# Kernel tuning notes

Measured on AMD Instinct MI355X. Metric: run time of the kernel, lower is better.

## Reference

```python
"""Two layers of a hybrid decoder trunk with parallel head groups (Hymba-style).

Inputs:
  x         (BATCH, SEQ, D_MODEL)  residual stream
  p         (DEPTH, BATCH, SEQ, PLE_DIM) per-layer input embeddings
  positions (BATCH, SEQ) int32 token positions (used for rotary angles)
  plus per-layer weights stacked along a leading DEPTH axis.
Output: (BATCH, SEQ, D_MODEL).

Per layer (sandwich RMSNorm around every sub-layer):
  h += 1/2 * post(SwiGLU_a(pre(h)))
  h +=       post(W_out [ norm(MLA heads) ; norm(dilated-window heads) ])
  h += 1/2 * post(SwiGLU_b(pre(h)))
  h +=       post((p[i] W_ple) * sigmoid(pre(h) W_gate))
"""
import jax, jax.numpy as jnp
from jax import lax

D_MODEL = 1024
BATCH = 4
SEQ = 8192
DEPTH = 2

PLE_DIM = 256
D_MIX = D_MODEL
MLA_HEADS = 8
MLA_NOPE = 64
MLA_ROPE = 32
MLA_V = 64
Q_LORA = 256
KV_LORA = 128
DIL_HEADS = 8
DIL_HEAD_DIM = 64
DIL_CONFIGS = ((128, 1), (512, 4), (2048, 16))
D_FF = 2816
MACARON = 0.5
ROPE_THETA = 10000.0
EPS = 1e-6
Q_BLOCK = 128
NEG = -1e30
N_NORMS = 8

MLA_WIDTH = MLA_HEADS * MLA_V
DIL_WIDTH = DIL_HEADS * DIL_HEAD_DIM
N_IN = Q_LORA + KV_LORA + MLA_ROPE + 3 * DIL_WIDTH


def rmsnorm(x, g):
    xf = x.astype(jnp.float32)
    y = xf * lax.rsqrt(jnp.mean(xf * xf, axis=-1, keepdims=True) + EPS)
    return (y * g.astype(jnp.float32)).astype(x.dtype)


def rope_tables(positions, dim, dtype):
    inv = ROPE_THETA ** (-jnp.arange(0, dim, 2, dtype=jnp.float32) / dim)
    ang = positions.astype(jnp.float32)[..., None] * inv
    return jnp.cos(ang)[:, :, None, :].astype(dtype), jnp.sin(ang)[:, :, None, :].astype(dtype)


def apply_rope(x, cos, sin):
    x1, x2 = jnp.split(x, 2, axis=-1)
    return jnp.concatenate([x1 * cos - x2 * sin, x2 * cos + x1 * sin], axis=-1)


def swiglu(x, w_gate, w_up, w_down):
    return (jax.nn.silu(x @ w_gate) * (x @ w_up)) @ w_down


def mla_attention(q_nope, q_rope, k_nope, k_rope, v):
    """Causal MLA attention swept over 128-query blocks.
    q_nope (B,S,H,NOPE), q_rope (B,S,H,ROPE), k_nope (B,S,H,NOPE), k_rope (B,S,ROPE), v (B,S,H,V)."""
    B, S, H, _ = q_nope.shape
    nb = S // Q_BLOCK
    scale = (MLA_NOPE + MLA_ROPE) ** -0.5
    key_pos = jnp.arange(S)

    def block(n):
        start = n * Q_BLOCK
        qn = lax.dynamic_slice_in_dim(q_nope, start, Q_BLOCK, axis=1)
        qr = lax.dynamic_slice_in_dim(q_rope, start, Q_BLOCK, axis=1)
        s = (jnp.einsum('bqhd,bkhd->bhqk', qn, k_nope)
             + jnp.einsum('bqhd,bkd->bhqk', qr, k_rope)).astype(jnp.float32) * scale
        q_pos = start + jnp.arange(Q_BLOCK)
        causal = key_pos[None, :] <= q_pos[:, None]
        s = jnp.where(causal[None, None], s, NEG)
        w = jax.nn.softmax(s, axis=-1).astype(v.dtype)
        return jnp.einsum('bhqk,bkhd->bqhd', w, v)

    out = lax.map(block, jnp.arange(nb))
    return out.transpose(1, 0, 2, 3, 4).reshape(B, S, H * v.shape[-1])


def dilated_branch(q, k, v, window, dilation):
    """Causal dilated sliding window: query t attends to t, t-d, ..., t-window.
    Keys are gathered by stride: each residue class mod d becomes a contiguous
    subsequence on which a banded window of window//d (+self) is applied.
    Returns output (B,S,H,dh) and log softmax denominator (B,S,H) in float32."""
    B, S, H, dh = q.shape
    L = S // dilation
    w_sub = window // dilation
    nb = -(-L // Q_BLOCK)
    Lp = nb * Q_BLOCK

    def to_sub(t):
        t = t.reshape(B, L, dilation, H, dh).transpose(0, 2, 1, 3, 4).reshape(B * dilation, L, H, dh)
        t = jnp.pad(t, ((0, 0), (0, Lp - L), (0, 0), (0, 0)))
        return t.reshape(B * dilation, nb, Q_BLOCK, H, dh)

    def with_prev(t):
        prev = jnp.pad(t, ((0, 0), (1, 0), (0, 0), (0, 0), (0, 0)))[:, :-1]
        return jnp.concatenate([prev, t], axis=2)

    qs, ks, vs = to_sub(q), to_sub(k), to_sub(v)
    kk, vv = with_prev(ks), with_prev(vs)
    s = jnp.einsum('gnqhd,gnkhd->gnhqk', qs, kk).astype(jnp.float32) * (dh ** -0.5)
    qi = jnp.arange(Q_BLOCK)[:, None]
    ki = jnp.arange(2 * Q_BLOCK)[None, :]
    dist = qi + Q_BLOCK - ki
    key_sub = jnp.arange(nb)[:, None, None] * Q_BLOCK + ki[None] - Q_BLOCK
    valid = (dist >= 0)[None] & (dist <= w_sub)[None] & (key_sub >= 0)
    s = jnp.where(valid[None, :, None], s, NEG)
    m = jnp.max(s, axis=-1, keepdims=True)
    e = jnp.exp(s - m)
    den = jnp.sum(e, axis=-1, keepdims=True)
    lse = (m + jnp.log(den))[..., 0]
    o = jnp.einsum('gnhqk,gnkhd->gnqhd', (e / den).astype(v.dtype), vv)
    o = (o.reshape(B * dilation, Lp, H, dh)[:, :L]
         .reshape(B, dilation, L, H, dh).transpose(0, 2, 1, 3, 4).reshape(B, S, H, dh))
    lse = (lse.transpose(0, 1, 3, 2).reshape(B * dilation, Lp, H)[:, :L]
           .reshape(B, dilation, L, H).transpose(0, 2, 1, 3).reshape(B, S, H))
    return o, lse


def dilated_attention(q, k, v):
    outs, lses = [], []
    for window, dilation in DIL_CONFIGS:
        o, l = dilated_branch(q, k, v, window, dilation)
        outs.append(o)
        lses.append(l)
    wts = jax.nn.softmax(jnp.stack(lses, axis=0), axis=0).astype(q.dtype)
    return jnp.einsum('kbsh,kbshd->bshd', wts, jnp.stack(outs, axis=0))


def hybrid_mixer(h, cos_m, sin_m, cos_d, sin_d, w_in, q_norm, w_q_up, kv_norm, w_kv_up, grp_gain, w_out):
    B, S, _ = h.shape
    z = h @ w_in
    c0 = Q_LORA
    c1 = c0 + KV_LORA
    c2 = c1 + MLA_ROPE
    q_lat, kv_lat, k_rope, qkv_d = jnp.split(z, [c0, c1, c2], axis=-1)
    q = (rmsnorm(q_lat, q_norm) @ w_q_up).reshape(B, S, MLA_HEADS, MLA_NOPE + MLA_ROPE)
    q_nope = q[..., :MLA_NOPE]
    q_rope = apply_rope(q[..., MLA_NOPE:], cos_m, sin_m)
    kv = (rmsnorm(kv_lat, kv_norm) @ w_kv_up).reshape(B, S, MLA_HEADS, MLA_NOPE + MLA_V)
    k_nope, v_mla = kv[..., :MLA_NOPE], kv[..., MLA_NOPE:]
    k_rope = apply_rope(k_rope[:, :, None, :], cos_m, sin_m)[:, :, 0]
    o_mla = mla_attention(q_nope, q_rope, k_nope, k_rope, v_mla)
    qd, kd, vd = [t.reshape(B, S, DIL_HEADS, DIL_HEAD_DIM) for t in jnp.split(qkv_d, 3, axis=-1)]
    qd = apply_rope(qd, cos_d, sin_d)
    kd = apply_rope(kd, cos_d, sin_d)
    o_dil = dilated_attention(qd, kd, vd).reshape(B, S, DIL_WIDTH)
    merged = jnp.concatenate([rmsnorm(o_mla, grp_gain[:MLA_WIDTH]),
                              rmsnorm(o_dil, grp_gain[MLA_WIDTH:])], axis=-1)
    return merged @ w_out


def setup_inputs(seed: int = 0) -> dict:
    key = jax.random.key(seed)
    ks = jax.random.split(key, 16)
    f32 = jnp.float32

    def w(k, shape, fan_in):
        return jax.random.normal(k, shape, f32) * (fan_in ** -0.5)

    def gain(k, shape):
        return 1.0 + 0.02 * jax.random.normal(k, shape, f32)

    return {
        "x": jax.random.normal(ks[0], (BATCH, SEQ, D_MODEL), f32),
        "p": jax.random.normal(ks[1], (DEPTH, BATCH, SEQ, PLE_DIM), f32),
        "positions": jnp.broadcast_to(jnp.arange(SEQ, dtype=jnp.int32), (BATCH, SEQ)),
        "norm_gains": gain(ks[2], (DEPTH, N_NORMS, D_MODEL)),
        "w_in": w(ks[3], (DEPTH, D_MODEL, N_IN), D_MODEL),
        "q_norm": gain(ks[4], (DEPTH, Q_LORA)),
        "w_q_up": w(ks[5], (DEPTH, Q_LORA, MLA_HEADS * (MLA_NOPE + MLA_ROPE)), Q_LORA),
        "kv_norm": gain(ks[6], (DEPTH, KV_LORA)),
        "w_kv_up": w(ks[7], (DEPTH, KV_LORA, MLA_HEADS * (MLA_NOPE + MLA_V)), KV_LORA),
        "group_out_norm": gain(ks[8], (DEPTH, D_MIX)),
        "w_out": w(ks[9], (DEPTH, D_MIX, D_MODEL), D_MIX),
        "ffn_gate": w(ks[10], (DEPTH, 2, D_MODEL, D_FF), D_MODEL),
        "ffn_up": w(ks[11], (DEPTH, 2, D_MODEL, D_FF), D_MODEL),
        "ffn_down": w(ks[12], (DEPTH, 2, D_FF, D_MODEL), D_FF),
        "w_ple": w(ks[13], (DEPTH, PLE_DIM, D_MODEL), PLE_DIM),
        "w_ple_gate": w(ks[14], (DEPTH, D_MODEL, D_MODEL), D_MODEL),
    }


def reference(x, p, positions, norm_gains, w_in, q_norm, w_q_up, kv_norm, w_kv_up,
              group_out_norm, w_out, ffn_gate, ffn_up, ffn_down, w_ple, w_ple_gate):
    cos_m, sin_m = rope_tables(positions, MLA_ROPE, x.dtype)
    cos_d, sin_d = rope_tables(positions, DIL_HEAD_DIM, x.dtype)
    h = x
    for i in range(DEPTH):
        g = norm_gains[i]
        f = swiglu(rmsnorm(h, g[0]), ffn_gate[i, 0], ffn_up[i, 0], ffn_down[i, 0])
        h = h + MACARON * rmsnorm(f, g[1])
        mix = hybrid_mixer(rmsnorm(h, g[2]), cos_m, sin_m, cos_d, sin_d, w_in[i], q_norm[i],
                           w_q_up[i], kv_norm[i], w_kv_up[i], group_out_norm[i], w_out[i])
        h = h + rmsnorm(mix, g[3])
        f = swiglu(rmsnorm(h, g[4]), ffn_gate[i, 1], ffn_up[i, 1], ffn_down[i, 1])
        h = h + MACARON * rmsnorm(f, g[5])
        gate = jax.nn.sigmoid(rmsnorm(h, g[6]) @ w_ple_gate[i])
        h = h + rmsnorm((p[i].astype(h.dtype) @ w_ple[i]) * gate, g[7])
    return h
```

## Files before the change

### kernel.hip

```cpp
#include <hip/hip_runtime.h>
#include <hip/hip_cooperative_groups.h>
#include <cstdio>
#include <cstdint>
#include <cmath>
namespace cg = cooperative_groups;
namespace pg8 {
#define PG8_LAS __attribute__((address_space(3)))
typedef unsigned short bf16_t;
typedef short bf16x8 __attribute__((ext_vector_type(8)));
typedef float f32x4 __attribute__((ext_vector_type(4)));
typedef unsigned u32x4 __attribute__((ext_vector_type(4)));
constexpr int BM = 256, BK = 64, HALF = 128, HTB = HALF * BK * 2  , STAGE_BYTES = 8 * HTB, NXCD = 8, WGM = 8;

__host__ __device__ __forceinline__ int lds_byte(int r, int c) { const int st = (r >> 4) * 2 + (c >> 5), rr = r & 15, cc = c & 31, ob = rr * 64 + cc * 2; return st * 1024 + (ob ^ (((ob >> 9) & 1) << 5)); }
__host__ __device__ __forceinline__ void stage_rc(int b, int& R, int& C) { const int st = b / 1024, sb = b % 1024, swz = sb ^ (((sb >> 9) & 1) << 5); R = (st >> 1) * 16 + swz / 64; C = (st & 1) * 32 + (swz % 64) / 2; }
__host__ __device__ __forceinline__ int perm32(int rho) { const int n = rho >> 4, i = rho & 15; return 8 * (i >> 2) + 4 * n + (i & 3); }

struct Unit { int pm, pn; };
struct Gemm { const bf16_t* A; const bf16_t* Bt; int M, N, K; };

struct StaticOrder {
    int nM, nN, nwg, G, c;
    __host__ __device__ void init(int M, int N, int G_, int c_) { nM = M / BM; nN = N / BM; nwg = nM * nN; G = G_; c = c_; }
    __host__ __device__ bool next(int i, Unit& u) const {
// ... 378 lines not shown
    }
}

template <bool HAS_F, bool HIN_BF, bool HOUT_BF>
__device__ __forceinline__ void resnorm_rows(const void* hin, void* hout, const bf16* f, float alpha, const float* ga, const float* gb, bf16* xn, int gw, int NGW, int lane) {
  if constexpr (HAS_F && HIN_BF) {
    int m = gw; if (m >= T) return;
    v2u ch[4], cf[4];
    { const v2u* hr = (const v2u*)((const bf16*)hin + (size_t)m * 2048) + lane; const v2u* fr = (const v2u*)(f + (size_t)m * D) + lane;
#pragma unroll
      for (int j = 0; j < 4; ++j) { ch[j] = hr[64 * j]; cf[j] = fr[64 * j]; } }
    fx4 g1[4], g2[4];
#pragma unroll
    for (int j = 0; j < 4; ++j) { g1[j] = ((const fx4*)ga)[lane + 64 * j]; g2[j] = ((const fx4*)gb)[lane + 64 * j]; }
    for (; m < T; m += NGW) {
        const int mn = m + NGW; v2u nh[4], nf[4];
        if (mn < T) { const v2u* hr = (const v2u*)((const bf16*)hin + (size_t)mn * 2048) + lane; const v2u* fr = (const v2u*)(f + (size_t)mn * D) + lane;
#pragma unroll
            for (int j = 0; j < 4; ++j) { nh[j] = hr[64 * j]; nf[j] = fr[64 * j]; } }
        fx4 hv[4], fv[4]; float ss = 0.f;
#pragma unroll
        for (int j = 0; j < 4; ++j) { hv[j] = (fx4){bflo(ch[j].x), bfhi(ch[j].x), bflo(ch[j].y), bfhi(ch[j].y)}; fv[j] = (fx4){bflo(cf[j].x), bfhi(cf[j].x), bflo(cf[j].y), bfhi(cf[j].y)};
            ss += (fv[j].x * fv[j].x + fv[j].y * fv[j].y) + (fv[j].z * fv[j].z + fv[j].w * fv[j].w); }
        const float rstd = fast_rsq(wave_sum(ss) * (1.0f / D) + EPS) * alpha;
#pragma unroll
        for (int j = 0; j < 4; ++j) hv[j] = hv[j] + fv[j] * g1[j] * rstd;
        if (HOUT_BF) { v2u* ho = (v2u*)((bf16*)hout + (size_t)m * 2048) + lane;
#pragma unroll
            for (int j = 0; j < 4; ++j) ho[64 * j] = (v2u){pk2(hv[j].x, hv[j].y), pk2(hv[j].z, hv[j].w)};
        } else { fx4* ho = (fx4*)((float*)hout + (size_t)m * D) + lane;
#pragma unroll
            for (int j = 0; j < 4; ++j) ho[64 * j] = hv[j]; }
        float s2 = 0.f;
#pragma unroll
        for (int j = 0; j < 4; ++j) s2 += (hv[j].x * hv[j].x + hv[j].y * hv[j].y) + (hv[j].z * hv[j].z + hv[j].w * hv[j].w);
        const float rstd2 = fast_rsq(wave_sum(s2) * (1.0f / D) + EPS);
        v2u* xo = (v2u*)(xn + (size_t)m * D) + lane;
#pragma unroll
        for (int j = 0; j < 4; ++j) { const fx4 y = hv[j] * g2[j] * rstd2; xo[64 * j] = (v2u){pk2(y.x, y.y), pk2(y.z, y.w)}; }
#pragma unroll
        for (int j = 0; j < 4; ++j) { ch[j] = nh[j]; cf[j] = nf[j]; }
    }
  } else {
    for (int m = gw; m < T; m += NGW) {
        fx4 hv[4];
        if (HIN_BF) {
            const v2u* hr = (const v2u*)((const bf16*)hin + (size_t)m * 2048) + lane;
#pragma unroll
            for (int j = 0; j < 4; ++j) { const v2u w = hr[64 * j]; hv[j] = (fx4){bflo(w.x), bfhi(w.x), bflo(w.y), bfhi(w.y)}; }
        } else {
            const fx4* hr = (const fx4*)((const float*)hin + (size_t)m * D) + lane;
#pragma unroll
            for (int j = 0; j < 4; ++j) hv[j] = hr[64 * j];
        }
        if (HAS_F) {
            const v2u* fr = (const v2u*)(f + (size_t)m * D) + lane;
            fx4 fv[4]; float ss = 0.f;
#pragma unroll
            for (int j = 0; j < 4; ++j) { const v2u w = fr[64 * j]; fv[j] = (fx4){bflo(w.x), bfhi(w.x), bflo(w.y), bfhi(w.y)}; ss += (fv[j].x * fv[j].x + fv[j].y * fv[j].y) + (fv[j].z * fv[j].z + fv[j].w * fv[j].w); }
            const float rstd = fast_rsq(wave_sum(ss) * (1.0f / D) + EPS) * alpha;
#pragma unroll
            for (int j = 0; j < 4; ++j) { const fx4 g = ((const fx4*)ga)[lane + 64 * j]; hv[j] = hv[j] + fv[j] * g * rstd; }
        }
        if (HOUT_BF) {
            v2u* ho = (v2u*)((bf16*)hout + (size_t)m * 2048) + lane;
#pragma unroll
            for (int j = 0; j < 4; ++j) ho[64 * j] = (v2u){pk2(hv[j].x, hv[j].y), pk2(hv[j].z, hv[j].w)};
        } else {
            fx4* ho = (fx4*)((float*)hout + (size_t)m * D) + lane;
#pragma unroll
            for (int j = 0; j < 4; ++j) ho[64 * j] = hv[j];
        }
        float s2 = 0.f;
#pragma unroll
        for (int j = 0; j < 4; ++j) s2 += (hv[j].x * hv[j].x + hv[j].y * hv[j].y) + (hv[j].z * hv[j].z + hv[j].w * hv[j].w);
        const float rstd2 = fast_rsq(wave_sum(s2) * (1.0f / D) + EPS);
        v2u* xo = (v2u*)(xn + (size_t)m * D) + lane;
#pragma unroll
        for (int j = 0; j < 4; ++j) { const fx4 g = ((const fx4*)gb)[lane + 64 * j]; const fx4 y = hv[j] * g * rstd2; xo[64 * j] = (v2u){pk2(y.x, y.y), pk2(y.z, y.w)}; }
    }
  }
}

__device__ __forceinline__ void mixer_prep_rows(const Params& P, unsigned char* ws, int layer, int gw, int NGW, int lane) {
    bf16* Z = (bf16*)(ws + OFF_HID); bf16* qkv = (bf16*)(ws + OFF_QLN); bf16* Kc = (bf16*)(ws + OFF_KCAT);
    const float* cosM = (const float*)(ws + OFF_TAB); const float* sinM = cosM + (size_t)T * 16; const float* cosD = sinM + (size_t)T * 16; const float* sinD = cosD + (size_t)T * 32;
    const float* qn = P.in[5] + (size_t)layer * QL; const float* kvn = P.in[7] + (size_t)layer * KVL;
    for (int m = gw; m < T; m += NGW) {
        bf16* z = Z + (size_t)m * NINP;
        {
            const v2u w = ((const v2u*)z)[lane]; const fx4 v = {bflo(w.x), bfhi(w.x), bflo(w.y), bfhi(w.y)};
            const float ss = (v.x * v.x + v.y * v.y) + (v.z * v.z + v.w * v.w);
            const float rstd = fast_rsq(wave_sum(ss) * (1.0f / QL) + EPS);
            const fx4 g = ((const fx4*)qn)[lane]; const fx4 y = v * g * rstd;
            ((v2u*)(qkv + (size_t)m * 384))[lane] = (v2u){pk2(y.x, y.y), pk2(y.z, y.w)};
        }
        {
            const unsigned w = ((const unsigned*)(z + 256))[lane]; const float a = bflo(w), b = bfhi(w);
            const float rstd = fast_rsq(wave_sum(a * a + b * b) * (1.0f / KVL) + EPS);
            const fx2 g = ((const fx2*)kvn)[lane];
            ((unsigned*)(qkv + (size_t)m * 384 + 256))[lane] = pk2(a * g.x * rstd, b * g.y * rstd);
        }
        if (lane < 16) {
            const float x1 = __uint_as_float((unsigned)z[384 + lane] << 16), x2 = __uint_as_float((unsigned)z[400 + lane] << 16);
            const float c = cosM[(size_t)m * 16 + lane], s = sinM[(size_t)m * 16 + lane];
            const unsigned o = pk2(x1 * c - x2 * s, x2 * c + x1 * s);
            bf16* kr = Kc + (size_t)m * 768 + 64 + lane;
#pragma unroll
            for (int h = 0; h < 8; ++h) { kr[h * 96] = (bf16)(o & 0xffffu); kr[h * 96 + 16] = (bf16)(o >> 16); }
        }
        {
            const int head = lane >> 3, c4 = lane & 7;
            const fx4 cs = ((const fx4*)(cosD + (size_t)m * 32))[c4], sn = ((const fx4*)(sinD + (size_t)m * 32))[c4];
#pragma unroll
            for (int w = 0; w < 2; ++w) {
                bf16* base = z + (w == 0 ? 416 : 928) + head * 64 + 4 * c4;
                const v2u a = *(const v2u*)base, b = *(const v2u*)(base + 32);
                const fx4 x1 = {bflo(a.x), bfhi(a.x), bflo(a.y), bfhi(a.y)}, x2 = {bflo(b.x), bfhi(b.x), bflo(b.y), bfhi(b.y)};
                const fx4 o1 = x1 * cs - x2 * sn, o2 = x2 * cs + x1 * sn;
                *(v2u*)base = (v2u){pk2(o1.x, o1.y), pk2(o1.z, o1.w)};
                *(v2u*)(base + 32) = (v2u){pk2(o2.x, o2.y), pk2(o2.z, o2.w)};
            }
        }
    }
}

__device__ __forceinline__ void merge_rows(const Params& P, unsigned char* ws, int layer, int gw, int NGW, int lane) {
    bf16* XN = (bf16*)(ws + OFF_XN); const bf16* Fb = (const bf16*)(ws + OFF_F); const float* LSE = (const float*)(ws + OFF_LSE);
    const float* gg = P.in[9] + (size_t)layer * D;
    const int head = lane >> 3;
    for (int m = gw; m < T; m += NGW) {
        const v4u wm = *(const v4u*)(XN + (size_t)m * D + 8 * lane);
        const v4u w2 = *(const v4u*)(XN + (size_t)m * D + 512 + 8 * lane);
        const v4u w0 = *(const v4u*)(Fb + (size_t)m * 512 + 8 * lane);
        const v4u w1 = *(const v4u*)(Fb + (size_t)T * 512 + (size_t)m * 512 + 8 * lane);
        const float L0 = LSE[(size_t)m * 8 + head], L1 = LSE[(size_t)T * 8 + (size_t)m * 8 + head], L2 = LSE[(size_t)2 * T * 8 + (size_t)m * 8 + head];
        const float mx = fmaxf(L0, fmaxf(L1, L2));
        float e0 = fast_exp2(L0 - mx), e1 = fast_exp2(L1 - mx), e2 = fast_exp2(L2 - mx);
        const float inv = fast_rcp(e0 + e1 + e2); e0 *= inv; e1 *= inv; e2 *= inv;
        float om[8] = {bflo(wm.x), bfhi(wm.x), bflo(wm.y), bfhi(wm.y), bflo(wm.z), bfhi(wm.z), bflo(wm.w), bfhi(wm.w)};
        float a0[8] = {bflo(w0.x), bfhi(w0.x), bflo(w0.y), bfhi(w0.y), bflo(w0.z), bfhi(w0.z), bflo(w0.w), bfhi(w0.w)};
        float a1[8] = {bflo(w1.x), bfhi(w1.x), bflo(w1.y), bfhi(w1.y), bflo(w1.z), bfhi(w1.z), bflo(w1.w), bfhi(w1.w)};
        float a2[8] = {bflo(w2.x), bfhi(w2.x), bflo(w2.y), bfhi(w2.y), bflo(w2.z), bfhi(w2.z), bflo(w2.w), bfhi(w2.w)};
        float od[8]; float ssm = 0.f, ssd = 0.f;
#pragma unroll
        for (int e = 0; e < 8; ++e) { od[e] = e0 * a0[e] + e1 * a1[e] + e2 * a2[e]; ssm += om[e] * om[e]; ssd += od[e] * od[e]; }
        const float rm = fast_rsq(wave_sum(ssm) * (1.0f / 512) + EPS), rd = fast_rsq(wave_sum(ssd) * (1.0f / 512) + EPS);
        const fx4 gm0 = ((const fx4*)gg)[2 * lane], gm1 = ((const fx4*)gg)[2 * lane + 1], gd0 = ((const fx4*)(gg + 512))[2 * lane], gd1 = ((const fx4*)(gg + 512))[2 * lane + 1];
        v4u o;
        o.x = pk2(om[0] * gm0.x * rm, om[1] * gm0.y * rm); o.y = pk2(om[2] * gm0.z * rm, om[3] * gm0.w * rm); o.z = pk2(om[4] * gm1.x * rm, om[5] * gm1.y * rm); o.w = pk2(om[6] * gm1.z * rm, om[7] * gm1.w * rm);
        *(v4u*)(XN + (size_t)m * D + 8 * lane) = o;
        o.x = pk2(od[0] * gd0.x * rd, od[1] * gd0.y * rd); o.y = pk2(od[2] * gd0.z * rd, od[3] * gd0.w * rd); o.z = pk2(od[4] * gd1.x * rd, od[5] * gd1.y * rd); o.w = pk2(od[6] * gd1.z * rd, od[7] * gd1.w * rd);
        *(v4u*)(XN + (size_t)m * D + 512 + 8 * lane) = o;
    }
}

__device__ __forceinline__ void convert_p(const Params& P, unsigned char* ws, int layer, int gtid, int NT) {
    const fx4* src = (const fx4*)(P.in[1] + (size_t)layer * T * PLE); v4u* dst = (v4u*)(ws + OFF_QLN);
    for (int i = gtid; i < T * PLE / 8; i += NT) { const fx4 a = src[2 * i], b = src[2 * i + 1]; dst[i] = (v4u){pk2(a.x, a.y), pk2(a.z, a.w), pk2(b.x, b.y), pk2(b.z, b.w)}; }
}

struct AttnArgs {
    const bf16* Q; int qs;
    const bf16* K; int ks;
    const bf16* V; int vs;
    bf16* O; int os;
    float* L; int ls;
    const float* cosT; const float* sinT;
    int q0; float c;
};
template <int DQK, bool WIN>
__device__ __forceinline__ void attn_unit(LAS unsigned char* lds, const AttnArgs& a) {
    constexpr int KCH = DQK / 8, NKC = 64 * KCH, NC = NKC + 512, NIT = (NC + 511) / 512;
    constexpr int KRS = DQK * 2 + 16, KBYTES = 64 * KRS, BUFB = KBYTES + 8192;
    constexpr int NDS = DQK / 16;
    int tid_ = threadIdx.x; asm volatile("" : "+v"(tid_));
    const int tid = tid_, lane = tid & 63, wid = __builtin_amdgcn_readfirstlane(tid >> 6), r32 = lane & 31, hi = lane >> 5;
    const int qw0 = a.q0 + 32 * wid, qpos = qw0 + r32;
    const int t_hi = (a.q0 + 256) >> 6;
    const int t_lo = WIN ? (a.q0 >= 128 ? ((a.q0 - 128) >> 6) : 0) : 0;
    v4u st[NIT];
#pragma unroll
    for (int it = 0; it < NIT; ++it) { const int c = tid + 512 * it;
        if (c < NC) { if (c < NKC) { const int row = c / KCH, ch = c % KCH; st[it] = *(const v4u*)(a.K + (long)(64 * t_lo + row) * a.ks + ch * 8); }
                      else { const int c2 = c - NKC, row = c2 >> 3, ch = c2 & 7; st[it] = *(const v4u*)(a.V + (long)(64 * t_lo + row) * a.vs + ch * 8); } } }
    hx8 qf[NDS];
    { const bf16* qrow = a.Q + (long)qpos * a.qs + 8 * hi;
#pragma unroll
      for (int ds = 0; ds < NDS; ++ds) qf[ds] = *(const hx8*)(qrow + 16 * ds);
      if (DQK == 96) {
          const fx4* cp = (const fx4*)(a.cosT + (long)qpos * 16 + 8 * hi); const fx4* sp = (const fx4*)(a.sinT + (long)qpos * 16 + 8 * hi);
          const fx4 c0 = cp[0], c1 = cp[1], s0 = sp[0], s1 = sp[1];
          const float cc[8] = {c0.x, c0.y, c0.z, c0.w, c1.x, c1.y, c1.z, c1.w}, sn[8] = {s0.x, s0.y, s0.z, s0.w, s1.x, s1.y, s1.z, s1.w};
          float n1[8], n2[8];
#pragma unroll
          for (int j = 0; j < 8; ++j) { const float x1 = __uint_as_float((unsigned)(unsigned short)qf[NDS - 2][j] << 16), x2 = __uint_as_float((unsigned)(unsigned short)qf[NDS - 1][j] << 16);
              n1[j] = x1 * cc[j] - x2 * sn[j]; n2[j] = x2 * cc[j] + x1 * sn[j]; }
          qf[NDS - 2] = __builtin_bit_cast(hx8, (v4u){pk2(n1[0], n1[1]), pk2(n1[2], n1[3]), pk2(n1[4], n1[5]), pk2(n1[6], n1[7])});
          qf[NDS - 1] = __builtin_bit_cast(hx8, (v4u){pk2(n2[0], n2[1]), pk2(n2[2], n2[3]), pk2(n2[4], n2[5]), pk2(n2[6], n2[7])});
      } }
#pragma unroll
    for (int it = 0; it < NIT; ++it) { const int c = tid + 512 * it;
        if (c < NC) { if (c < NKC) { const int row = c / KCH, ch = c % KCH; *(LAS v4u*)(lds + row * KRS + ch * 16) = st[it]; }
                      else { const int c2 = c - NKC, row = c2 >> 3, ch = c2 & 7; *(LAS v4u*)(lds + KBYTES + (ch >> 2) * 4096 + row * 64 + (ch & 3) * 16) = st[it]; } } }
    __syncthreads();
    float m_run = -INFINITY, l_run = 0.f;
    fx16 o[2];
#pragma unroll
    for (int r = 0; r < 16; ++r) { o[0][r] = 0.f; o[1][r] = 0.f; }
    const int vlane = ((lane >> 4) & 1) * 32 + (lane & 3) * 8 + (4 * hi + ((lane & 15) >> 2)) * 64;
    int cur = 0;
    for (int t = t_lo; t < t_hi; ++t) {
        const bool more = (t + 1 < t_hi);
        if (more) {
#pragma unroll
            for (int it = 0; it < NIT; ++it) { const int c = tid + 512 * it;
                if (c < NC) { if (c < NKC) { const int row = c / KCH, ch = c % KCH; st[it] = *(const v4u*)(a.K + (long)(64 * (t + 1) + row) * a.ks + ch * 8); }
                              else { const int c2 = c - NKC, row = c2 >> 3, ch = c2 & 7; st[it] = *(const v4u*)(a.V + (long)(64 * (t + 1) + row) * a.vs + ch * 8); } } }
        }
        const bool need = (64 * t <= qw0 + 31) && (!WIN || (64 * t + 63 >= qw0 - 128));
        if (need) {
            const LAS unsigned char* kb_ = lds + cur * BUFB; const LAS unsigned char* vb_ = kb_ + KBYTES + vlane;
            fx16 p[2];
#pragma unroll
            for (int kb = 0; kb < 2; ++kb) {
#pragma unroll
                for (int r = 0; r < 16; ++r) p[kb][r] = 0.f;
#pragma unroll
                for (int ds = 0; ds < NDS; ++ds) {
                    const hx8 kf = *(const LAS hx8*)(kb_ + (32 * kb + r32) * KRS + (16 * ds + 8 * hi) * 2);
                    p[kb] = __builtin_amdgcn_mfma_f32_32x32x16_bf16(kf, qf[ds], p[kb], 0, 0, 0);
                }
            }
            const bool domask = WIN || (64 * t + 63 > qw0);
            float mx = -INFINITY;
            if (domask) {
#pragma unroll
                for (int kb = 0; kb < 2; ++kb)
#pragma unroll
                    for (int r = 0; r < 16; ++r) {
                        const int kv = 64 * t + 32 * kb + (r & 3) + 8 * (r >> 2) + 4 * hi;
                        const bool ok = (kv <= qpos) && (!WIN || (qpos - kv <= 128));
                        const float v = ok ? p[kb][r] : -INFINITY; p[kb][r] = v; mx = fmaxf(mx, v);
                    }
            } else {
#pragma unroll
                for (int kb = 0; kb < 2; ++kb)
#pragma unroll
                    for (int r = 0; r < 16; ++r) mx = fmaxf(mx, p[kb][r]);
            }
            mx = fmaxf(mx, __shfl_xor(mx, 32));
            const float mnew = fmaxf(m_run, mx * a.c);
            const float muse = (mnew == -INFINITY) ? 0.f : mnew;
            const float alpha = fast_exp2(m_run - muse);
            m_run = mnew;
            float rs = 0.f;
#pragma unroll
            for (int kb = 0; kb < 2; ++kb)
#pragma unroll
                for (int r = 0; r < 16; ++r) { const float e = fast_exp2(__builtin_fmaf(p[kb][r], a.c, -muse)); p[kb][r] = e; rs += e; }
            l_run = l_run * alpha + rs;
#pragma unroll
            for (int r = 0; r < 16; ++r) { o[0][r] *= alpha; o[1][r] *= alpha; }
            hx8 pb[4];
#pragma unroll
            for (int ks = 0; ks < 4; ++ks) { const int kb = ks >> 1, s8 = (ks & 1) * 8;
                pb[ks] = __builtin_bit_cast(hx8, (v4u){pk2(p[kb][s8 + 0], p[kb][s8 + 1]), pk2(p[kb][s8 + 2], p[kb][s8 + 3]), pk2(p[kb][s8 + 4], p[kb][s8 + 5]), pk2(p[kb][s8 + 6], p[kb][s8 + 7])}); }
#pragma unroll
            for (int db = 0; db < 2; ++db)
#pragma unroll
                for (int ks = 0; ks < 4; ++ks) {
                    const hx4 lo = __builtin_bit_cast(hx4, __builtin_amdgcn_ds_read_tr16_b64_v4i16((LAS hx4*)(vb_ + db * 4096 + ks * 1024)));
                    const hx4 hh = __builtin_bit_cast(hx4, __builtin_amdgcn_ds_read_tr16_b64_v4i16((LAS hx4*)(vb_ + db * 4096 + ks * 1024 + 512)));
                    const hx8 vf = {lo[0], lo[1], lo[2], lo[3], hh[0], hh[1], hh[2], hh[3]};
                    o[db] = __builtin_amdgcn_mfma_f32_32x32x16_bf16(vf, pb[ks], o[db], 0, 0, 0);
                }
        }
        if (more) {
            LAS unsigned char* nb_ = lds + (cur ^ 1) * BUFB;
#pragma unroll
            for (int it = 0; it < NIT; ++it) { const int c = tid + 512 * it;
                if (c < NC) { if (c < NKC) { const int row = c / KCH, ch = c % KCH; *(LAS v4u*)(nb_ + row * KRS + ch * 16) = st[it]; }
                              else { const int c2 = c - NKC, row = c2 >> 3, ch = c2 & 7; *(LAS v4u*)(nb_ + KBYTES + (ch >> 2) * 4096 + row * 64 + (ch & 3) * 16) = st[it]; } } }
        }
        __syncthreads();
        cur ^= 1;
    }
    const float lt = l_run + __shfl_xor(l_run, 32);
    const float inv = fast_rcp(lt);
    bf16* orow = a.O + (long)qpos * a.os;
#pragma unroll
    for (int db = 0; db < 2; ++db)
#pragma unroll
        for (int g = 0; g < 4; ++g) {
            const v2u w = {pk2(o[db][4 * g] * inv, o[db][4 * g + 1] * inv), pk2(o[db][4 * g + 2] * inv, o[db][4 * g + 3] * inv)};
            *(v2u*)(orow + 32 * db + 8 * g + 4 * hi) = w;
        }
    if (WIN) { if (hi == 0) a.L[(long)qpos * a.ls] = m_run + __builtin_amdgcn_logf(lt); }
}

__device__ __forceinline__ void win_load(const AttnArgs& a, v4u (&st)[6][2]) {
    int tid_ = threadIdx.x; asm volatile("" : "+v"(tid_));
    const int srow = tid_ >> 3, sch = tid_ & 7;
    const int t_hi = (a.q0 + 256) >> 6, t_lo = a.q0 >= 128 ? ((a.q0 - 128) >> 6) : 0, nt = t_hi - t_lo;
#pragma unroll
    for (int s = 0; s < 6; ++s) if (s < nt) {
        st[s][0] = *(const v4u*)(a.K + (long)(64 * (t_lo + s) + srow) * a.ks + sch * 8);
        st[s][1] = *(const v4u*)(a.V + (long)(64 * (t_lo + s) + srow) * a.vs + sch * 8);
    }
}
__device__ __forceinline__ void attn_unit_win(LAS unsigned char* lds, const AttnArgs& a, v4u (&st)[6][2], bool has_next, const AttnArgs& an) {
    constexpr int DQK = 64; constexpr bool WIN = true;
    constexpr int KRS = DQK * 2 + 16, KBYTES = 64 * KRS, BUFB = KBYTES + 8192, NDS = DQK / 16;
    int tid_ = threadIdx.x; asm volatile("" : "+v"(tid_));
    const int tid = tid_, lane = tid & 63, wid = __builtin_amdgcn_readfirstlane(tid >> 6), r32 = lane & 31, hi = lane >> 5;
    const int qw0 = a.q0 + 32 * wid, qpos = qw0 + r32;
    const int t_hi = (a.q0 + 256) >> 6;
    const int t_lo = a.q0 >= 128 ? ((a.q0 - 128) >> 6) : 0;
    const int nt = t_hi - t_lo;
    const int srow = tid >> 3, sch = tid & 7;
    hx8 qf[NDS];
    { const bf16* qrow = a.Q + (long)qpos * a.qs + 8 * hi;
#pragma unroll
      for (int ds = 0; ds < NDS; ++ds) qf[ds] = *(const hx8*)(qrow + 16 * ds); }
#pragma unroll
    for (int s = 0; s < 6; ++s) if (s < nt) {
        *(LAS v4u*)(lds + s * BUFB + srow * KRS + sch * 16) = st[s][0];
        *(LAS v4u*)(lds + s * BUFB + KBYTES + (sch >> 2) * 4096 + srow * 64 + (sch & 3) * 16) = st[s][1];
    }
    __syncthreads();
    if (has_next) win_load(an, st);
    float m_run = -INFINITY, l_run = 0.f;
    fx16 o[2];
#pragma unroll
    for (int r = 0; r < 16; ++r) { o[0][r] = 0.f; o[1][r] = 0.f; }
    const int vlane = ((lane >> 4) & 1) * 32 + (lane & 3) * 8 + (4 * hi + ((lane & 15) >> 2)) * 64;
    for (int t = t_lo; t < t_hi; ++t) {
        const bool need = (64 * t <= qw0 + 31) && (64 * t + 63 >= qw0 - 128);
        if (need) {
            const LAS unsigned char* kb_ = lds + (t - t_lo) * BUFB; const LAS unsigned char* vb_ = kb_ + KBYTES + vlane;
            fx16 p[2];
#pragma unroll
            for (int kb = 0; kb < 2; ++kb) {
#pragma unroll
                for (int r = 0; r < 16; ++r) p[kb][r] = 0.f;
#pragma unroll
                for (int ds = 0; ds < NDS; ++ds) {
                    const hx8 kf = *(const LAS hx8*)(kb_ + (32 * kb + r32) * KRS + (16 * ds + 8 * hi) * 2);
                    p[kb] = __builtin_amdgcn_mfma_f32_32x32x16_bf16(kf, qf[ds], p[kb], 0, 0, 0);
                }
            }
            const bool domask = WIN || (64 * t + 63 > qw0);
            float mx = -INFINITY;
            if (domask) {
#pragma unroll
                for (int kb = 0; kb < 2; ++kb)
#pragma unroll
                    for (int r = 0; r < 16; ++r) {
                        const int kv = 64 * t + 32 * kb + (r & 3) + 8 * (r >> 2) + 4 * hi;
                        const bool ok = (kv <= qpos) && (!WIN || (qpos - kv <= 128));
                        const float v = ok ? p[kb][r] : -INFINITY; p[kb][r] = v; mx = fmaxf(mx, v);
                    }
            } else {
#pragma unroll
                for (int kb = 0; kb < 2; ++kb)
#pragma unroll
                    for (int r = 0; r < 16; ++r) mx = fmaxf(mx, p[kb][r]);
            }
            mx = fmaxf(mx, __shfl_xor(mx, 32));
            const float mnew = fmaxf(m_run, mx * a.c);
            const float muse = (mnew == -INFINITY) ? 0.f : mnew;
            const float alpha = fast_exp2(m_run - muse);
            m_run = mnew;
            float rs = 0.f;
#pragma unroll
            for (int kb = 0; kb < 2; ++kb)
#pragma unroll
                for (int r = 0; r < 16; ++r) { const float e = fast_exp2(__builtin_fmaf(p[kb][r], a.c, -muse)); p[kb][r] = e; rs += e; }
            l_run = l_run * alpha + rs;
#pragma unroll
            for (int r = 0; r < 16; ++r) { o[0][r] *= alpha; o[1][r] *= alpha; }
            hx8 pb[4];
#pragma unroll
            for (int ks = 0; ks < 4; ++ks) { const int kb = ks >> 1, s8 = (ks & 1) * 8;
                pb[ks] = __builtin_bit_cast(hx8, (v4u){pk2(p[kb][s8 + 0], p[kb][s8 + 1]), pk2(p[kb][s8 + 2], p[kb][s8 + 3]), pk2(p[kb][s8 + 4], p[kb][s8 + 5]), pk2(p[kb][s8 + 6], p[kb][s8 + 7])}); }
#pragma unroll
            for (int db = 0; db < 2; ++db)
#pragma unroll
                for (int ks = 0; ks < 4; ++ks) {
                    const hx4 lo = __builtin_bit_cast(hx4, __builtin_amdgcn_ds_read_tr16_b64_v4i16((LAS hx4*)(vb_ + db * 4096 + ks * 1024)));
                    const hx4 hh = __builtin_bit_cast(hx4, __builtin_amdgcn_ds_read_tr16_b64_v4i16((LAS hx4*)(vb_ + db * 4096 + ks * 1024 + 512)));
                    const hx8 vf = {lo[0], lo[1], lo[2], lo[3], hh[0], hh[1], hh[2], hh[3]};
                    o[db] = __builtin_amdgcn_mfma_f32_32x32x16_bf16(vf, pb[ks], o[db], 0, 0, 0);
                }
        }
    }
    const float lt = l_run + __shfl_xor(l_run, 32);
    const float inv = fast_rcp(lt);
    bf16* orow = a.O + (long)qpos * a.os;
#pragma unroll
    for (int db = 0; db < 2; ++db)
#pragma unroll
        for (int g = 0; g < 4; ++g) {
            const v2u w = {pk2(o[db][4 * g] * inv, o[db][4 * g + 1] * inv), pk2(o[db][4 * g + 2] * inv, o[db][4 * g + 3] * inv)};
            *(v2u*)(orow + 32 * db + 8 * g + 4 * hi) = w;
        }
    if (WIN) { if (hi == 0) a.L[(long)qpos * a.ls] = m_run + __builtin_amdgcn_logf(lt); }
    __syncthreads();
}

__device__ __forceinline__ void attention_phase(unsigned char* ws, LAS unsigned char* lds) {
    int bx_ = blockIdx.x; asm volatile("" : "+s"(bx_));
    const int G = gridDim.x, c = bx_;
    const float* cosM = (const float*)(ws + OFF_TAB); const float* sinM = cosM + (size_t)T * 16;
    bf16* XN = (bf16*)(ws + OFF_XN); bf16* Fb = (bf16*)(ws + OFF_F); float* LSE = (float*)(ws + OFF_LSE);
    const bf16* Z = (const bf16*)(ws + OFF_HID); const bf16* Qb = (const bf16*)(ws + OFF_Q);
    const bf16* Kc = (const bf16*)(ws + OFF_KCAT); const bf16* Vm = (const bf16*)(ws + OFF_V);
#ifdef EXP_MLA2
    for (int rep_ = 0; rep_ < 2; ++rep_)
#endif
    for (int pi0 = c, rnd = 0; pi0 < 512; pi0 += G, ++rnd) {
        int pi = pi0;
        if (G == 256) { const int xcd = c & 7, j = c >> 3; pi = ((4 * xcd + 2 * rnd + (j >> 4)) << 4) | (j & 15); }
        const int bh = pi >> 4, s = pi & 15, b = bh >> 3, h = bh & 7;
        const size_t tok0 = (size_t)b * SEQ;
        AttnArgs a;
        a.Q = Qb + tok0 * 768 + h * 96; a.qs = 768; a.K = Kc + tok0 * 768 + h * 96; a.ks = 768; a.V = Vm + tok0 * 512 + h * 64; a.vs = 512;
        a.O = XN + tok0 * D + h * 64; a.os = D; a.L = nullptr; a.ls = 0; a.cosT = cosM + tok0 * 16; a.sinT = sinM + tok0 * 16;
        a.c = 0.10206207261596577f * 1.4426950408889634f;
        for (int half = 0; half < 2; ++half) { a.q0 = half ? 256 * s : 256 * (31 - s); attn_unit<96, false>(lds, a); }
    }
#ifdef EXP_DIL2
    for (int rep_ = 0; rep_ < 2; ++rep_)
#endif
    {
        v4u st[6][2]; AttnArgs a, an;
#define WIN_ARGS(u_, A_) do { const int br = (u_) >> 10, rem = (u_) & 1023, b = rem >> 8, h = (rem >> 5) & 7, idx = rem & 31; \
        const int dil = (br == 0) ? 1 : (br == 1 ? 4 : 16); const int nsub = 32 / dil; const int r = idx / nsub, n = idx % nsub; \
        const size_t tok0 = (size_t)b * SEQ + r; \
        A_.Q = Z + tok0 * NINP + 416 + h * 64; A_.qs = NINP * dil; A_.K = Z + tok0 * NINP + 928 + h * 64; A_.ks = A_.qs; A_.V = Z + tok0 * NINP + 1440 + h * 64; A_.vs = A_.qs; \
        if (br < 2) { A_.O = Fb + (size_t)br * T * 512 + tok0 * 512 + h * 64; A_.os = 512 * dil; } \
        else { A_.O = XN + tok0 * D + 512 + h * 64; A_.os = D * dil; } \
        A_.L = LSE + (size_t)br * T * 8 + tok0 * 8 + h; A_.ls = 8 * dil; A_.cosT = nullptr; A_.sinT = nullptr; \
        A_.c = 0.125f * 1.4426950408889634f; A_.q0 = 256 * n; } while (0)
        int u = c;
        if (u < 3072) { WIN_ARGS(u, a); win_load(a, st); }
        for (; u < 3072; u += G) {
            const bool hn = (u + G) < 3072;
            if (hn) WIN_ARGS(u + G, an); else an = a;
            attn_unit_win(lds, a, st, hn, an);
            a = an;
        }
#undef WIN_ARGS
    }
}

#define XB_TMO      128
#define XB_XCNT(j)  (256  + 64 * (j))
#define XB_XSUB(j)  (1280 + 64 * (j))
#define XB_XGEN(j)  (2304 + 64 * (j))
#define XB_TOP      3328
#define XB_TOPGEN   3392
#define XCD_BAR_WORDS 3456
#define XB_SPIN_CAP (1u << 18)

__device__ __forceinline__ unsigned xb_ld(unsigned* p)              { return __hip_atomic_load(p, __ATOMIC_RELAXED, __HIP_MEMORY_SCOPE_AGENT); }
__device__ __forceinline__ unsigned xb_add(unsigned* p, unsigned v) { return __hip_atomic_fetch_add(p, v, __ATOMIC_RELAXED, __HIP_MEMORY_SCOPE_AGENT); }
__device__ __forceinline__ unsigned xb_xcc_id() { return (unsigned)__builtin_amdgcn_s_getreg((3 << 11) | 20) & 0xFu; }
#define XB_SPIN(cond, bar) do { unsigned _sp = 0; while (cond) { __builtin_amdgcn_s_sleep(1); \
    if ((++_sp & 255u) == 0u) { if (xb_ld(&(bar)[XB_TMO])) break; if (_sp > XB_SPIN_CAP) { atomicAdd(&(bar)[XB_TMO], 1u); break; } } } } while (0)

struct XcdBarrier {
    unsigned* bar; unsigned x;
    volatile LAS unsigned* st;
};

__device__ __forceinline__ XcdBarrier xcd_barrier_post(unsigned* bar, volatile LAS unsigned* st) {
    XcdBarrier b; b.bar = bar; b.x = xb_xcc_id(); b.st = st;
    if (threadIdx.x == 0) (void)xb_add(&bar[XB_XCNT(b.x)], 1u);
    return b;
}
__device__ __forceinline__ void xcd_barrier_complete(unsigned* bar, unsigned x, unsigned& nloc, unsigned& nx) {
    const unsigned G = gridDim.x * gridDim.y * gridDim.z;
    unsigned sum, cnt, mine, sp = 0u;
    for (;;) {
        sum = 0u; cnt = 0u; mine = 0u;
#pragma unroll
        for (unsigned j = 0; j < 16; ++j) { const unsigned c = xb_ld(&bar[XB_XCNT(j)]); sum += c; cnt += (c > 0u) ? 1u : 0u; mine = (j == x) ? c : mine; }
        if (sum == G) break;
        __builtin_amdgcn_s_sleep(1);
        if ((++sp & 255u) == 0u) { if (xb_ld(&bar[XB_TMO])) break; if (sp > XB_SPIN_CAP) { atomicAdd(&bar[XB_TMO], 1u); break; } }
    }
    nloc = mine > 0u ? mine : 1u; nx = cnt > 0u ? cnt : 1u;
}

__device__ __forceinline__ void xcd_barrier(const XcdBarrier& b) {
    asm volatile("s_waitcnt vmcnt(0)" ::: "memory");
    __syncthreads();
    if (threadIdx.x == 0) {
        unsigned* bar = b.bar;
        __builtin_amdgcn_s_waitcnt(0);
        unsigned nloc = b.st[0], nx = b.st[1];
        if (nloc == 0u) { xcd_barrier_complete(bar, b.x, nloc, nx); b.st[0] = nloc; b.st[1] = nx; }
        const unsigned old = xb_add(&bar[XB_XSUB(b.x)], 1u);
        const unsigned gen = old / nloc;
        if (old + 1u == (gen + 1u) * nloc) {
            __builtin_amdgcn_fence(__ATOMIC_RELEASE, "agent");
            asm volatile("s_waitcnt vmcnt(0)" ::: "memory");
            const unsigned og = xb_add(&bar[XB_TOP], 1u);
            const unsigned tg = og / nx;
            if (og + 1u == (tg + 1u) * nx) xb_add(&bar[XB_TOPGEN], 1u);
            else XB_SPIN(xb_ld(&bar[XB_TOPGEN]) == tg, bar);
            __builtin_amdgcn_fence(__ATOMIC_ACQUIRE, "agent");
// ... 159 lines not shown
```

Before: 4.859 ms.

## Stage two KV tiles per sync in MLA attention and prefetch rows in prep/merge

Replaces the causal MLA attention unit with a variant that stages two 64-key tiles per iteration into a double-buffered LDS region. This halves the number of barriers and global-load rounds per query block. The row-wise mixer prep and merge passes now software-prefetch the next row's loads into registers and hoist per-layer gain loads out of their loops. The trade-off is more LDS and register pressure, which may lower occupancy or cause spills.

```diff
diff --git a/kernel.hip b/kernel.hip
--- a/kernel.hip
+++ b/kernel.hip
@@ -484,59 +484,75 @@
   }
 }
 
+struct PrepRow { v2u q; unsigned kv; unsigned short x1, x2; float c, s; fx4 cs, sn; v2u a0, b0, a1, b1; };
 __device__ __forceinline__ void mixer_prep_rows(const Params& P, unsigned char* ws, int layer, int gw, int NGW, int lane) {
     bf16* Z = (bf16*)(ws + OFF_HID); bf16* qkv = (bf16*)(ws + OFF_QLN); bf16* Kc = (bf16*)(ws + OFF_KCAT);
     const float* cosM = (const float*)(ws + OFF_TAB); const float* sinM = cosM + (size_t)T * 16; const float* cosD = sinM + (size_t)T * 16; const float* sinD = cosD + (size_t)T * 32;
     const float* qn = P.in[5] + (size_t)layer * QL; const float* kvn = P.in[7] + (size_t)layer * KVL;
-    for (int m = gw; m < T; m += NGW) {
+    const int head = lane >> 3, c4 = lane & 7;
+    const fx4 gq = ((const fx4*)qn)[lane]; const fx2 gkv = ((const fx2*)kvn)[lane];
+#define PREP_LOAD(R_, m_) do { const bf16* z_ = Z + (size_t)(m_) * NINP; R_.q = ((const v2u*)z_)[lane]; R_.kv = ((const unsigned*)(z_ + 256))[lane]; \
+        R_.x1 = z_[384 + (lane & 15)]; R_.x2 = z_[400 + (lane & 15)]; R_.c = cosM[(size_t)(m_) * 16 + (lane & 15)]; R_.s = sinM[(size_t)(m_) * 16 + (lane & 15)]; \
+        R_.cs = ((const fx4*)(cosD + (size_t)(m_) * 32))[c4]; R_.sn = ((const fx4*)(sinD + (size_t)(m_) * 32))[c4]; \
+        const bf16* b0_ = z_ + 416 + head * 64 + 4 * c4; const bf16* b1_ = z_ + 928 + head * 64 + 4 * c4; \
+        R_.a0 = *(const v2u*)b0_; R_.b0 = *(const v2u*)(b0_ + 32); R_.a1 = *(const v2u*)b1_; R_.b1 = *(const v2u*)(b1_ + 32); } while (0)
+    int m = gw; if (m >= T) return;
+    PrepRow cur; PREP_LOAD(cur, m);
+    for (; m < T; m += NGW) {
+        const int mn = m + NGW; PrepRow nxt = cur;
+        if (mn < T) PREP_LOAD(nxt, mn);
         bf16* z = Z + (size_t)m * NINP;
         {
-            const v2u w = ((const v2u*)z)[lane]; const fx4 v = {bflo(w.x), bfhi(w.x), bflo(w.y), bfhi(w.y)};
+            const v2u w = cur.q; const fx4 v = {bflo(w.x), bfhi(w.x), bflo(w.y), bfhi(w.y)};
             const float ss = (v.x * v.x + v.y * v.y) + (v.z * v.z + v.w * v.w);
             const float rstd = fast_rsq(wave_sum(ss) * (1.0f / QL) + EPS);
-            const fx4 g = ((const fx4*)qn)[lane]; const fx4 y = v * g * rstd;
+            const fx4 y = v * gq * rstd;
             ((v2u*)(qkv + (size_t)m * 384))[lane] = (v2u){pk2(y.x, y.y), pk2(y.z, y.w)};
         }
         {
-            const unsigned w = ((const unsigned*)(z + 256))[lane]; const float a = bflo(w), b = bfhi(w);
+            const unsigned w = cur.kv; const float a = bflo(w), b = bfhi(w);
             const float rstd = fast_rsq(wave_sum(a * a + b * b) * (1.0f / KVL) + EPS);
-            const fx2 g = ((const fx2*)kvn)[lane];
-            ((unsigned*)(qkv + (size_t)m * 384 + 256))[lane] = pk2(a * g.x * rstd, b * g.y * rstd);
+            ((unsigned*)(qkv + (size_t)m * 384 + 256))[lane] = pk2(a * gkv.x * rstd, b * gkv.y * rstd);
         }
         if (lane < 16) {
-            const float x1 = __uint_as_float((unsigned)z[384 + lane] << 16), x2 = __uint_as_float((unsigned)z[400 + lane] << 16);
-            const float c = cosM[(size_t)m * 16 + lane], s = sinM[(size_t)m * 16 + lane];
-            const unsigned o = pk2(x1 * c - x2 * s, x2 * c + x1 * s);
+            const float x1 = __uint_as_float((unsigned)cur.x1 << 16), x2 = __uint_as_float((unsigned)cur.x2 << 16);
+            const unsigned o = pk2(x1 * cur.c - x2 * cur.s, x2 * cur.c + x1 * cur.s);
             bf16* kr = Kc + (size_t)m * 768 + 64 + lane;
 #pragma unroll
             for (int h = 0; h < 8; ++h) { kr[h * 96] = (bf16)(o & 0xffffu); kr[h * 96 + 16] = (bf16)(o >> 16); }
         }
         {
-            const int head = lane >> 3, c4 = lane & 7;
-            const fx4 cs = ((const fx4*)(cosD + (size_t)m * 32))[c4], sn = ((const fx4*)(sinD + (size_t)m * 32))[c4];
 #pragma unroll
             for (int w = 0; w < 2; ++w) {
                 bf16* base = z + (w == 0 ? 416 : 928) + head * 64 + 4 * c4;
-                const v2u a = *(const v2u*)base, b = *(const v2u*)(base + 32);
+                const v2u a = (w == 0) ? cur.a0 : cur.a1, b = (w == 0) ? cur.b0 : cur.b1;
                 const fx4 x1 = {bflo(a.x), bfhi(a.x), bflo(a.y), bfhi(a.y)}, x2 = {bflo(b.x), bfhi(b.x), bflo(b.y), bfhi(b.y)};
-                const fx4 o1 = x1 * cs - x2 * sn, o2 = x2 * cs + x1 * sn;
+                const fx4 o1 = x1 * cur.cs - x2 * cur.sn, o2 = x2 * cur.cs + x1 * cur.sn;
                 *(v2u*)base = (v2u){pk2(o1.x, o1.y), pk2(o1.z, o1.w)};
                 *(v2u*)(base + 32) = (v2u){pk2(o2.x, o2.y), pk2(o2.z, o2.w)};
             }
         }
-    }
-}
-
+        cur = nxt;
+    }
+#undef PREP_LOAD
+}
+
+struct MergeRow { v4u wm, w2, w0, w1; float L0, L1, L2; };
 __device__ __forceinline__ void merge_rows(const Params& P, unsigned char* ws, int layer, int gw, int NGW, int lane) {
     bf16* XN = (bf16*)(ws + OFF_XN); const bf16* Fb = (const bf16*)(ws + OFF_F); const float* LSE = (const float*)(ws + OFF_LSE);
     const float* gg = P.in[9] + (size_t)layer * D;
     const int head = lane >> 3;
-    for (int m = gw; m < T; m += NGW) {
-        const v4u wm = *(const v4u*)(XN + (size_t)m * D + 8 * lane);
-        const v4u w2 = *(const v4u*)(XN + (size_t)m * D + 512 + 8 * lane);
-        const v4u w0 = *(const v4u*)(Fb + (size_t)m * 512 + 8 * lane);
-        const v4u w1 = *(const v4u*)(Fb + (size_t)T * 512 + (size_t)m * 512 + 8 * lane);
-        const float L0 = LSE[(size_t)m * 8 + head], L1 = LSE[(size_t)T * 8 + (size_t)m * 8 + head], L2 = LSE[(size_t)2 * T * 8 + (size_t)m * 8 + head];
+    const fx4 gm0 = ((const fx4*)gg)[2 * lane], gm1 = ((const fx4*)gg)[2 * lane + 1], gd0 = ((const fx4*)(gg + 512))[2 * lane], gd1 = ((const fx4*)(gg + 512))[2 * lane + 1];
+#define MERGE_LOAD(R_, m_) do { R_.wm = *(const v4u*)(XN + (size_t)(m_) * D + 8 * lane); R_.w2 = *(const v4u*)(XN + (size_t)(m_) * D + 512 + 8 * lane); \
+        R_.w0 = *(const v4u*)(Fb + (size_t)(m_) * 512 + 8 * lane); R_.w1 = *(const v4u*)(Fb + (size_t)T * 512 + (size_t)(m_) * 512 + 8 * lane); \
+        R_.L0 = LSE[(size_t)(m_) * 8 + head]; R_.L1 = LSE[(size_t)T * 8 + (size_t)(m_) * 8 + head]; R_.L2 = LSE[(size_t)2 * T * 8 + (size_t)(m_) * 8 + head]; } while (0)
+    int m = gw; if (m >= T) return;
+    MergeRow cur; MERGE_LOAD(cur, m);
+    for (; m < T; m += NGW) {
+        const int mn = m + NGW; MergeRow nxt = cur;
+        if (mn < T) MERGE_LOAD(nxt, mn);
+        const v4u wm = cur.wm, w2 = cur.w2, w0 = cur.w0, w1 = cur.w1;
+        const float L0 = cur.L0, L1 = cur.L1, L2 = cur.L2;
         const float mx = fmaxf(L0, fmaxf(L1, L2));
         float e0 = fast_exp2(L0 - mx), e1 = fast_exp2(L1 - mx), e2 = fast_exp2(L2 - mx);
         const float inv = fast_rcp(e0 + e1 + e2); e0 *= inv; e1 *= inv; e2 *= inv;
@@ -548,13 +564,14 @@
 #pragma unroll
         for (int e = 0; e < 8; ++e) { od[e] = e0 * a0[e] + e1 * a1[e] + e2 * a2[e]; ssm += om[e] * om[e]; ssd += od[e] * od[e]; }
         const float rm = fast_rsq(wave_sum(ssm) * (1.0f / 512) + EPS), rd = fast_rsq(wave_sum(ssd) * (1.0f / 512) + EPS);
-        const fx4 gm0 = ((const fx4*)gg)[2 * lane], gm1 = ((const fx4*)gg)[2 * lane + 1], gd0 = ((const fx4*)(gg + 512))[2 * lane], gd1 = ((const fx4*)(gg + 512))[2 * lane + 1];
         v4u o;
         o.x = pk2(om[0] * gm0.x * rm, om[1] * gm0.y * rm); o.y = pk2(om[2] * gm0.z * rm, om[3] * gm0.w * rm); o.z = pk2(om[4] * gm1.x * rm, om[5] * gm1.y * rm); o.w = pk2(om[6] * gm1.z * rm, om[7] * gm1.w * rm);
         *(v4u*)(XN + (size_t)m * D + 8 * lane) = o;
         o.x = pk2(od[0] * gd0.x * rd, od[1] * gd0.y * rd); o.y = pk2(od[2] * gd0.z * rd, od[3] * gd0.w * rd); o.z = pk2(od[4] * gd1.x * rd, od[5] * gd1.y * rd); o.w = pk2(od[6] * gd1.z * rd, od[7] * gd1.w * rd);
         *(v4u*)(XN + (size_t)m * D + 512 + 8 * lane) = o;
-    }
+        cur = nxt;
+    }
+#undef MERGE_LOAD
 }
 
 __device__ __forceinline__ void convert_p(const Params& P, unsigned char* ws, int layer, int gtid, int NT) {
@@ -701,6 +718,131 @@
     if (WIN) { if (hi == 0) a.L[(long)qpos * a.ls] = m_run + __builtin_amdgcn_logf(lt); }
 }
 
+__device__ __forceinline__ void attn_unit_mla2(LAS unsigned char* lds, const AttnArgs& a) {
+    constexpr int DQK = 96; constexpr bool WIN = false;
+    constexpr int KCH = DQK / 8, NKC = 64 * KCH, NC = NKC + 512, SUB = 2, NCT = SUB * NC, NIT = NCT / 512;
+    constexpr int KRS = DQK * 2 + 16, KBYTES = 64 * KRS, BUFB = KBYTES + 8192, SBUF = SUB * BUFB;
+    constexpr int NDS = DQK / 16;
+    static_assert(NCT % 512 == 0, "staging chunks");
+    int tid_ = threadIdx.x; asm volatile("" : "+v"(tid_));
+    const int tid = tid_, lane = tid & 63, wid = __builtin_amdgcn_readfirstlane(tid >> 6), r32 = lane & 31, hi = lane >> 5;
+    const int qw0 = a.q0 + 32 * wid, qpos = qw0 + r32;
+    const int T_hi = (a.q0 + 256) >> 7;
+    v4u st[NIT];
+#define MLA2_GLOAD(TT_) do { _Pragma("unroll") for (int it = 0; it < NIT; ++it) { const int c0 = tid + 512 * it; const int sub = (c0 >= NC) ? 1 : 0; const int c = c0 - sub * NC; const int t64 = 2 * (TT_) + sub; \
+        if (c < NKC) { const int row = c / KCH, ch = c % KCH; st[it] = *(const v4u*)(a.K + (long)(64 * t64 + row) * a.ks + ch * 8); } \
+        else { const int c2 = c - NKC, row = c2 >> 3, ch = c2 & 7; st[it] = *(const v4u*)(a.V + (long)(64 * t64 + row) * a.vs + ch * 8); } } } while (0)
+#define MLA2_LWRITE(BASE_) do { _Pragma("unroll") for (int it = 0; it < NIT; ++it) { const int c0 = tid + 512 * it; const int sub = (c0 >= NC) ? 1 : 0; const int c = c0 - sub * NC; LAS unsigned char* sb_ = (BASE_) + sub * BUFB; \
+        if (c < NKC) { const int row = c / KCH, ch = c % KCH; *(LAS v4u*)(sb_ + row * KRS + ch * 16) = st[it]; } \
+        else { const int c2 = c - NKC, row = c2 >> 3, ch = c2 & 7; *(LAS v4u*)(sb_ + KBYTES + (ch >> 2) * 4096 + row * 64 + (ch & 3) * 16) = st[it]; } } } while (0)
+    MLA2_GLOAD(0);
+    hx8 qf[NDS];
+    { const bf16* qrow = a.Q + (long)qpos * a.qs + 8 * hi;
+#pragma unroll
+      for (int ds = 0; ds < NDS; ++ds) qf[ds] = *(const hx8*)(qrow + 16 * ds);
+      if (DQK == 96) {
+          const fx4* cp = (const fx4*)(a.cosT + (long)qpos * 16 + 8 * hi); const fx4* sp = (const fx4*)(a.sinT + (long)qpos * 16 + 8 * hi);
+          const fx4 c0 = cp[0], c1 = cp[1], s0 = sp[0], s1 = sp[1];
+          const float cc[8] = {c0.x, c0.y, c0.z, c0.w, c1.x, c1.y, c1.z, c1.w}, sn[8] = {s0.x, s0.y, s0.z, s0.w, s1.x, s1.y, s1.z, s1.w};
+          float n1[8], n2[8];
+#pragma unroll
+          for (int j = 0; j < 8; ++j) { const float x1 = __uint_as_float((unsigned)(unsigned short)qf[NDS - 2][j] << 16), x2 = __uint_as_float((unsigned)(unsigned short)qf[NDS - 1][j] << 16);
+              n1[j] = x1 * cc[j] - x2 * sn[j]; n2[j] = x2 * cc[j] + x1 * sn[j]; }
+          qf[NDS - 2] = __builtin_bit_cast(hx8, (v4u){pk2(n1[0], n1[1]), pk2(n1[2], n1[3]), pk2(n1[4], n1[5]), pk2(n1[6], n1[7])});
+          qf[NDS - 1] = __builtin_bit_cast(hx8, (v4u){pk2(n2[0], n2[1]), pk2(n2[2], n2[3]), pk2(n2[4], n2[5]), pk2(n2[6], n2[7])});
+      } }
+    MLA2_LWRITE(lds);
+    __syncthreads();
+    float m_run = -INFINITY, l_run = 0.f;
+    fx16 o[2];
+#pragma unroll
+    for (int r = 0; r < 16; ++r) { o[0][r] = 0.f; o[1][r] = 0.f; }
+    const int vlane = ((lane >> 4) & 1) * 32 + (lane & 3) * 8 + (4 * hi + ((lane & 15) >> 2)) * 64;
+    int cur = 0;
+    for (int TT = 0; TT < T_hi; ++TT) {
+        const bool more = (TT + 1 < T_hi);
+        if (more) MLA2_GLOAD(TT + 1);
+#pragma unroll
+        for (int sub = 0; sub < SUB; ++sub) {
+            const int t = 2 * TT + sub;
+            const bool need = (64 * t <= qw0 + 31);
+            if (need) {
+                const LAS unsigned char* kb_ = lds + cur * SBUF + sub * BUFB; const LAS unsigned char* vb_ = kb_ + KBYTES + vlane;
+            fx16 p[2];
+#pragma unroll
+            for (int kb = 0; kb < 2; ++kb) {
+#pragma unroll
+                for (int r = 0; r < 16; ++r) p[kb][r] = 0.f;
+#pragma unroll
+                for (int ds = 0; ds < NDS; ++ds) {
+                    const hx8 kf = *(const LAS hx8*)(kb_ + (32 * kb + r32) * KRS + (16 * ds + 8 * hi) * 2);
+                    p[kb] = __builtin_amdgcn_mfma_f32_32x32x16_bf16(kf, qf[ds], p[kb], 0, 0, 0);
+                }
+            }
+            const bool domask = WIN || (64 * t + 63 > qw0);
+            float mx = -INFINITY;
+            if (domask) {
+#pragma unroll
+                for (int kb = 0; kb < 2; ++kb)
+#pragma unroll
+                    for (int r = 0; r < 16; ++r) {
+                        const int kv = 64 * t + 32 * kb + (r & 3) + 8 * (r >> 2) + 4 * hi;
+                        const bool ok = (kv <= qpos) && (!WIN || (qpos - kv <= 128));
+                        const float v = ok ? p[kb][r] : -INFINITY; p[kb][r] = v; mx = fmaxf(mx, v);
+                    }
+            } else {
+#pragma unroll
+                for (int kb = 0; kb < 2; ++kb)
+#pragma unroll
+                    for (int r = 0; r < 16; ++r) mx = fmaxf(mx, p[kb][r]);
+            }
+            mx = fmaxf(mx, __shfl_xor(mx, 32));
+            const float mnew = fmaxf(m_run, mx * a.c);
+            const float muse = (mnew == -INFINITY) ? 0.f : mnew;
+            const float alpha = fast_exp2(m_run - muse);
+            m_run = mnew;
+            float rs = 0.f;
+#pragma unroll
+            for (int kb = 0; kb < 2; ++kb)
+#pragma unroll
+                for (int r = 0; r < 16; ++r) { const float e = fast_exp2(__builtin_fmaf(p[kb][r], a.c, -muse)); p[kb][r] = e; rs += e; }
+            l_run = l_run * alpha + rs;
+#pragma unroll
+            for (int r = 0; r < 16; ++r) { o[0][r] *= alpha; o[1][r] *= alpha; }
+            hx8 pb[4];
+#pragma unroll
+            for (int ks = 0; ks < 4; ++ks) { const int kb = ks >> 1, s8 = (ks & 1) * 8;
+                pb[ks] = __builtin_bit_cast(hx8, (v4u){pk2(p[kb][s8 + 0], p[kb][s8 + 1]), pk2(p[kb][s8 + 2], p[kb][s8 + 3]), pk2(p[kb][s8 + 4], p[kb][s8 + 5]), pk2(p[kb][s8 + 6], p[kb][s8 + 7])}); }
+#pragma unroll
+            for (int db = 0; db < 2; ++db)
+#pragma unroll
+                for (int ks = 0; ks < 4; ++ks) {
+                    const hx4 lo = __builtin_bit_cast(hx4, __builtin_amdgcn_ds_read_tr16_b64_v4i16((LAS hx4*)(vb_ + db * 4096 + ks * 1024)));
+                    const hx4 hh = __builtin_bit_cast(hx4, __builtin_amdgcn_ds_read_tr16_b64_v4i16((LAS hx4*)(vb_ + db * 4096 + ks * 1024 + 512)));
+                    const hx8 vf = {lo[0], lo[1], lo[2], lo[3], hh[0], hh[1], hh[2], hh[3]};
+                    o[db] = __builtin_amdgcn_mfma_f32_32x32x16_bf16(vf, pb[ks], o[db], 0, 0, 0);
+                }
+            }
+        }
+        if (more) MLA2_LWRITE(lds + (cur ^ 1) * SBUF);
+        __syncthreads();
+        cur ^= 1;
+    }
+#undef MLA2_GLOAD
+#undef MLA2_LWRITE
+    const float lt = l_run + __shfl_xor(l_run, 32);
+    const float inv = fast_rcp(lt);
+    bf16* orow = a.O + (long)qpos * a.os;
+#pragma unroll
+    for (int db = 0; db < 2; ++db)
+#pragma unroll
+        for (int g = 0; g < 4; ++g) {
+            const v2u w = {pk2(o[db][4 * g] * inv, o[db][4 * g + 1] * inv), pk2(o[db][4 * g + 2] * inv, o[db][4 * g + 3] * inv)};
+            *(v2u*)(orow + 32 * db + 8 * g + 4 * hi) = w;
+        }
+    if (WIN) { if (hi == 0) a.L[(long)qpos * a.ls] = m_run + __builtin_amdgcn_logf(lt); }
+}
+
 __device__ __forceinline__ void win_load(const AttnArgs& a, v4u (&st)[6][2]) {
     int tid_ = threadIdx.x; asm volatile("" : "+v"(tid_));
     const int srow = tid_ >> 3, sch = tid_ & 7;
@@ -830,7 +972,7 @@
         a.Q = Qb + tok0 * 768 + h * 96; a.qs = 768; a.K = Kc + tok0 * 768 + h * 96; a.ks = 768; a.V = Vm + tok0 * 512 + h * 64; a.vs = 512;
         a.O = XN + tok0 * D + h * 64; a.os = D; a.L = nullptr; a.ls = 0; a.cosT = cosM + tok0 * 16; a.sinT = sinM + tok0 * 16;
         a.c = 0.10206207261596577f * 1.4426950408889634f;
-        for (int half = 0; half < 2; ++half) { a.q0 = half ? 256 * s : 256 * (31 - s); attn_unit<96, false>(lds, a); }
+        for (int half = 0; half < 2; ++half) { a.q0 = half ? 256 * s : 256 * (31 - s); attn_unit_mla2(lds, a); }
     }
 #ifdef EXP_DIL2
     for (int rep_ = 0; rep_ < 2; ++rep_)
```

Result: faster. 4.701 ms (-3.2%).
